# Kernel optimization log

Measured on AMD Instinct MI355X. Metric: run time of the kernel, lower is better.

## Reference

```python
import functools
import jax, jax.numpy as jnp
from jax import lax

D_MODEL = 1024
BATCH = 32
SEQ = 256
DEPTH = 4
DEC_BATCH = 2
DEC_SEQ = 1024
PAST_LEN = 256

GRID_W = 64
HEAD_DIM = 64
RWKV_HEADS = 4
NAT_HEADS = 4
HGRN_HEADS = 4
SWA_HEADS = 4
SWA_KV_HEADS = 2
RWKV_W = RWKV_HEADS * HEAD_DIM
NAT_W = NAT_HEADS * HEAD_DIM
HGRN_W = HGRN_HEADS * HEAD_DIM
SWA_W = SWA_HEADS * HEAD_DIM
SWA_KV_W = SWA_KV_HEADS * HEAD_DIM
D_MIX = RWKV_W + NAT_W + HGRN_W + SWA_W
RWKV_LORA_RANK = 64
RWKV_GATE_RANK = 128
RWKV_DECAY_SCALE = 0.6065306597126334
RWKV_LN_EPS = 64e-5
NAT_KH = 8
NAT_KW = 16
NAT_QCOLS = 16
NAT_KCOLS = 32
HGRN_CHUNK = 64
SWA_WINDOW = 128
SWA_BLOCK = 128
CTX_QBLOCK = 128
ROPE_BASE = 10000.0
FFN_HIDDEN = 4 * D_MODEL
NORM_EPS = 1e-6
MASK_VALUE = -1e30
N_MOD = 6
ATTN_SCALE = HEAD_DIM ** -0.5
IN_SPLITS = (RWKV_W, RWKV_W, RWKV_W, RWKV_GATE_RANK, RWKV_LORA_RANK, RWKV_LORA_RANK, RWKV_LORA_RANK, RWKV_LORA_RANK,
             NAT_W, NAT_W, NAT_W,
             HGRN_W, HGRN_W, HGRN_W, HGRN_W, HGRN_W,
             SWA_W, SWA_KV_W, SWA_KV_W)
D_IN = 3 * RWKV_W + RWKV_GATE_RANK + 4 * RWKV_LORA_RANK + 3 * NAT_W + 5 * HGRN_W + SWA_W + 2 * SWA_KV_W


def _rms(x, gain):
    xf = x.astype(jnp.float32)
    y = xf * lax.rsqrt(jnp.mean(xf * xf, axis=-1, keepdims=True) + NORM_EPS)
    return y.astype(x.dtype) * gain


def _modulation(cond, w, b):
    m = jax.nn.silu(cond) @ w + b
    return m.reshape(cond.shape[0], N_MOD, D_MODEL)


def _split_cols(p):
    cuts, acc = [], 0
    for s in IN_SPLITS[:-1]:
        acc += s
        cuts.append(acc)
    return jnp.split(p, cuts, axis=-1)


def _heads(x, n):
    return x.reshape(x.shape[0], x.shape[1], n, HEAD_DIM)


def _shift_lerp(x, mu):
    prev = jnp.pad(x[:, :-1], ((0, 0), (1, 0), (0, 0)))
    return x + (prev - x) * mu


def _axial_rope(x):
    T = x.shape[1]
    t = jnp.arange(T)
    row = (t // GRID_W).astype(jnp.float32)
    col = (t % GRID_W).astype(jnp.float32)
    half = HEAD_DIM // 2
    nf = half // 2
    inv = 1.0 / (ROPE_BASE ** (jnp.arange(nf, dtype=jnp.float32) / nf))

    def rot(xa, pos):
        ang = pos[:, None] * inv[None, :]
        cs = jnp.cos(ang)[None, :, None, :].astype(x.dtype)
        sn = jnp.sin(ang)[None, :, None, :].astype(x.dtype)
        x1, x2 = xa[..., :nf], xa[..., nf:]
        return jnp.concatenate([x1 * cs - x2 * sn, x2 * cs + x1 * sn], axis=-1)

    return jnp.concatenate([rot(x[..., :half], row), rot(x[..., half:], col)], axis=-1)


def _ctx_attention(q, k, v, sink):
    B, L, H, dh = q.shape
    KV = k.shape[2]
    G = H // KV
    nb = L // CTX_QBLOCK
    qb = jnp.moveaxis((q * ATTN_SCALE).reshape(B, nb, CTX_QBLOCK, KV, G, dh), 1, 0)

    def one_block(qi):
        s = jnp.einsum('bqkgd,blkd->bkgql', qi, k).astype(jnp.float32)
        if sink is not None:
            col = jnp.broadcast_to(sink.reshape(KV, G)[None, :, :, None, None].astype(jnp.float32), s.shape[:-1] + (1,))
            s = jnp.concatenate([s, col], axis=-1)
        p = jax.nn.softmax(s, axis=-1)[..., :L]
        return jnp.einsum('bkgql,blkd->bqkgd', p.astype(v.dtype), v)

    o = lax.map(one_block, qb)
    return jnp.moveaxis(o, 0, 1).reshape(B, L, H * dh)


def _nat_latent(q, k, v, ck, cv, rpb):
    B, T, H, dh = q.shape
    dt = q.dtype
    rows = T // GRID_W
    kh = min(NAT_KH, rows)
    ncb = GRID_W // NAT_QCOLS
    row_start = jnp.clip(jnp.arange(rows) - kh // 2, 0, rows - kh)
    row_idx = row_start[:, None] + jnp.arange(kh)[None, :]
    qcol = jnp.arange(GRID_W).reshape(ncb, NAT_QCOLS)
    win_start = jnp.clip(qcol - NAT_KW // 2, 0, GRID_W - NAT_KW)
    kcol_start = jnp.clip(jnp.arange(ncb) * NAT_QCOLS - NAT_KW // 2, 0, GRID_W - NAT_KCOLS)
    col_idx = kcol_start[:, None] + jnp.arange(NAT_KCOLS)[None, :]
    kc = col_idx[:, None, :]
    col_ok = (kc >= win_start[..., None]) & (kc < win_start[..., None] + NAT_KW)
    roff = row_idx - jnp.arange(rows)[:, None] + NAT_KH - 1
    coff = jnp.clip(kc - qcol[..., None], -(NAT_KW - 1), NAT_KW - 1) + NAT_KW - 1
    bias = rpb[:, roff[:, None, None, :, None], coff[None, :, :, None, :]].astype(jnp.float32)
    kg = k.reshape(B, rows, GRID_W, H, dh)
    vg = v.reshape(B, rows, GRID_W, H, dh)
    ri = row_idx[:, :, None, None]
    ci = col_idx[None, None, :, :]
    kb = kg[:, ri, ci]
    vb = vg[:, ri, ci]
    qg = (q * ATTN_SCALE).reshape(B, rows, ncb, NAT_QCOLS, H, dh)
    s_loc = jnp.einsum('brcqhd,brackhd->bhrcqak', qg, kb).astype(jnp.float32) + bias
    s_loc = jnp.where(col_ok[None, :, :, None, :], s_loc, MASK_VALUE)
    nloc = kh * NAT_KCOLS
    s_loc = s_loc.reshape(B, H, rows, ncb, NAT_QCOLS, nloc)
    s_ctx = jnp.einsum('brcqhd,blhd->bhrcql', qg, ck).astype(jnp.float32)
    p = jax.nn.softmax(jnp.concatenate([s_loc, s_ctx], axis=-1), axis=-1)
    p_loc = p[..., :nloc].reshape(B, H, rows, ncb, NAT_QCOLS, kh, NAT_KCOLS).astype(dt)
    p_ctx = p[..., nloc:].astype(dt)
    o = jnp.einsum('bhrcqak,brackhd->brcqhd', p_loc, vb) + jnp.einsum('bhrcql,blhd->brcqhd', p_ctx, cv)
    return o.reshape(B, T, H * dh)


def _swa_latent(q, k, v, ck, cv, sink):
    B, T, H, dh = q.shape
    dt = q.dtype
    KV = k.shape[2]
    G = H // KV
    L = ck.shape[1]
    nb = T // SWA_BLOCK
    pad = ((0, 0), (SWA_BLOCK, SWA_BLOCK), (0, 0), (0, 0))
    kp, vp = jnp.pad(k, pad), jnp.pad(v, pad)
    idx = jnp.arange(nb)[:, None] * SWA_BLOCK + jnp.arange(3 * SWA_BLOCK)[None, :]
    kb, vb = kp[:, idx], vp[:, idx]
    qb = (q * ATTN_SCALE).reshape(B, nb, SWA_BLOCK, KV, G, dh)
    qpos = jnp.arange(nb)[:, None] * SWA_BLOCK + jnp.arange(SWA_BLOCK)[None, :]
    kpos = (idx - SWA_BLOCK)[:, None, :]
    ok = (jnp.abs(kpos - qpos[:, :, None]) <= SWA_WINDOW) & (kpos >= 0) & (kpos < T)
    s_loc = jnp.einsum('bnqkgd,bnskd->bnkgqs', qb, kb).astype(jnp.float32)
    s_loc = jnp.where(ok[None, :, None, None], s_loc, MASK_VALUE)
    s_ctx = jnp.einsum('bnqkgd,blkd->bnkgql', qb, ck).astype(jnp.float32)
    s_sink = jnp.broadcast_to(sink.reshape(KV, G)[None, None, :, :, None, None].astype(jnp.float32), s_loc.shape[:-1] + (1,))
    p = jax.nn.softmax(jnp.concatenate([s_loc, s_ctx, s_sink], axis=-1), axis=-1)
    nloc = 3 * SWA_BLOCK
    o = (jnp.einsum('bnkgqs,bnskd->bnqkgd', p[..., :nloc].astype(dt), vb)
         + jnp.einsum('bnkgql,blkd->bnqkgd', p[..., nloc:nloc + L].astype(dt), cv))
    return o.reshape(B, T, H * dh)


def _rwkv_direction(r, k, v, wh, ah, mu_rkv, mu_lora, w0, w2, a0, a2, k_k, k_a, r_k, s0):
    B, T, _ = r.shape
    dt = r.dtype
    r = _shift_lerp(r, mu_rkv[0])
    k = _shift_lerp(k, mu_rkv[1])
    v = _shift_lerp(v, mu_rkv[2])
    wh = _shift_lerp(wh, mu_lora[0])
    ah = _shift_lerp(ah, mu_lora[1])
    log_w = -RWKV_DECAY_SCALE * jax.nn.sigmoid((w0 + jnp.tanh(wh) @ w2).astype(jnp.float32))
    a = jax.nn.sigmoid((a0 + ah @ a2).astype(jnp.float32))
    hd = lambda t: t.reshape(B, T, RWKV_HEADS, HEAD_DIM).astype(jnp.float32)
    r, k, v, w, a = hd(r), hd(k), hd(v), hd(jnp.exp(log_w)), hd(a)
    kk = k * k_k.reshape(RWKV_HEADS, HEAD_DIM)
    kk = kk / jnp.maximum(jnp.sqrt(jnp.sum(kk * kk, axis=-1, keepdims=True)), 1e-12)
    k = k * (1.0 + (a - 1.0) * k_a.reshape(RWKV_HEADS, HEAD_DIM))

    def step(S, inp):
        r_t, w_t, k_t, v_t, kk_t, a_t = inp
        sa = jnp.einsum('bhvk,bhk->bhv', S, -kk_t)
        S = S * w_t[:, :, None, :] + sa[..., None] * (kk_t * a_t)[:, :, None, :] + v_t[..., None] * k_t[:, :, None, :]
        return S, jnp.einsum('bhvk,bhk->bhv', S, r_t)

    tm = lambda t: jnp.moveaxis(t, 1, 0)
    s_fin, y = lax.scan(step, s0.astype(jnp.float32), (tm(r), tm(w), tm(k), tm(v), tm(kk), tm(a)))
    y = jnp.moveaxis(y, 0, 1)
    bonus = jnp.sum(r * k * r_k, axis=-1, keepdims=True) * v
    return y, bonus, s_fin.astype(dt)


def _rwkv_mixer(r, k, v, gh, whf, ahf, whb, ahb, lw, s_f, s_b):
    B, T, _ = r.shape
    dt = r.dtype

    def direction(d, r_, k_, v_, wh_, ah_, s0):
        return _rwkv_direction(r_, k_, v_, wh_, ah_, lw['rw_mu_rkv'][d], lw['rw_mu_lora'][d], lw['rw_w0'][d],
                               lw['rw_w2'][d], lw['rw_a0'][d], lw['rw_a2'][d], lw['rw_kk'], lw['rw_ka'],
                               lw['rw_rk'], s0)

    rev = lambda t: t[:, ::-1]
    yf, bf, sf = direction(0, r, k, v, whf, ahf, s_f)
    yb, bb, sb = direction(1, rev(r), rev(k), rev(v), rev(whb), rev(ahb), s_b)
    y = yf + rev(yb)
    mu = jnp.mean(y, axis=-1, keepdims=True)
    var = jnp.mean(jnp.square(y - mu), axis=-1, keepdims=True)
    y = ((y - mu) * lax.rsqrt(var + RWKV_LN_EPS)).reshape(B, T, RWKV_W) * lw['rw_lnx_w'] + lw['rw_lnx_b']
    y = y + (bf + rev(bb)).reshape(B, T, RWKV_W)
    g = jax.nn.sigmoid(gh) @ lw['rw_g2']
    return y.astype(dt) * g, sf, sb


def _hgrn_direction(q, v, f_raw, lb, s0):
    B, T, H, N = q.shape
# ... rest of the reference not shown
```

## Files before the change

### kernel.hip

```cpp
#include <hip/hip_runtime.h>
#include <hip/hip_cooperative_groups.h>
#include <cstdio>
#include <cstdint>
namespace cg = cooperative_groups;

#ifndef ONE_LAUNCH
#define ONE_LAUNCH 1
#endif
#define PROBE_KIND -1
#define PROBE_SUB 0

#define DEV __device__ __forceinline__
#define LAS __attribute__((address_space(3)))
typedef unsigned short bf16_t;
typedef short bf16x8 __attribute__((ext_vector_type(8)));
typedef float f32x16 __attribute__((ext_vector_type(16)));
typedef __bf16 bf2_t __attribute__((ext_vector_type(2)));
typedef float f2_t __attribute__((ext_vector_type(2)));

constexpr int D = 1024, DIN = 3712, FF = 4096, NCTX = 8192, MT = 10240;
constexpr int NPH = 38;
constexpr int DINP = 3840;
constexpr int C_R = 0, C_K = 256, C_V = 512, C_GH = 768, C_WHF = 896, C_WHB = 1024;
constexpr int C_NQ = 1152, C_NK = 1408, C_NV = 1664;
// ... 121 lines not shown
}

constexpr int NT_LAYER = 928 + 256 + 1024 + 1024;
struct TileDesc { const float* W; bf16_t* WT; int K, N, kt, nt; };
DEV TileDesc layer_tile_desc(const Params& p, int l, int j) {
  TileDesc d;
  if (j < 928) { d.W = p.in[I_WIN] + (size_t)l * D * DIN; d.WT = (bf16_t*)(p.ws + OFF_WIN) + (size_t)l * DINP * D; d.K = D; d.N = DIN; d.kt = j / 58; d.nt = j % 58; return d; }
  j -= 928;
  if (j < 256) { d.W = p.in[I_WOUT] + (size_t)l * D * D; d.WT = (bf16_t*)(p.ws + OFF_WOUT) + (size_t)l * D * D; d.K = D; d.N = D; d.kt = j / 16; d.nt = j % 16; return d; }
  j -= 256;
  if (j < 1024) { d.W = p.in[I_FW1] + (size_t)l * D * FF; d.WT = (bf16_t*)(p.ws + OFF_W1) + (size_t)l * FF * D; d.K = D; d.N = FF; d.kt = j / 64; d.nt = j % 64; return d; }
  j -= 1024;
  d.W = p.in[I_FW2] + (size_t)l * FF * D; d.WT = (bf16_t*)(p.ws + OFF_W2) + (size_t)l * D * FF; d.K = FF; d.N = D; d.kt = j / 16; d.nt = j % 16; return d;
}
DEV void tile_load(const TileDesc& d, float4 (&v)[4]) {
  const int t = tid();
#pragma unroll
  for (int i = 0; i < 4; ++i) v[i] = *(const float4*)(d.W + (size_t)(d.kt * 64 + (t >> 4) + 16 * i) * d.N + d.nt * 64 + (t & 15) * 4);
}
DEV void tile_store(const TileDesc& d, const float4 (&v)[4], char* lds) {
  bf16_t* s = (bf16_t*)lds;
  const int t = tid();
#pragma unroll
  for (int i = 0; i < 4; ++i) {
    const int k = (t >> 4) + 16 * i, n4 = (t & 15) * 4;
    s[(n4 + 0) * 72 + k] = f2bf(v[i].x); s[(n4 + 1) * 72 + k] = f2bf(v[i].y);
    s[(n4 + 2) * 72 + k] = f2bf(v[i].z); s[(n4 + 3) * 72 + k] = f2bf(v[i].w);
  }
  __syncthreads();
#pragma unroll
  for (int i = 0; i < 2; ++i) {
    const int n = (t >> 3) + 32 * i, kc = t & 7;
    const uint4 o = *(const uint4*)(s + n * 72 + kc * 8);
    *(uint4*)(d.WT + (size_t)(d.nt * 64 + n) * d.K + d.kt * 64 + kc * 8) = o;
  }
  __syncthreads();
}
DEV void layer_tiles(const Params& p, int l, int lo, int hi, int vb, int nvb, char* lds0) {
  const int hf = half_id(); char* lds = lds0 + hf * 65536;
  int it = lo + vb * 2 + hf;
  if (it >= hi) return;
  float4 vn[4];
  TileDesc dn = layer_tile_desc(p, l, it);
  tile_load(dn, vn);
  for (; it < hi; it += nvb * 2) {
    float4 vc[4] = {vn[0], vn[1], vn[2], vn[3]};
    const TileDesc dc = dn;
    if (it + nvb * 2 < hi) { dn = layer_tile_desc(p, l, it + nvb * 2); tile_load(dn, vn); }
    tile_store(dc, vc, lds);
  }
}

DEV void phase0(const Params& p, char* lds0) {
  const int hf = half_id(); char* lds = lds0 + hf * 65536;
  const int nitems = 386 + 4 + 20;
  for (int it = blockIdx.x * 2 + hf; it < nitems; it += gridDim.x * 2) {
    if (it < 384) { mod_item(p, it / 96, it % 96, lds); continue; }
    if (it == 384) { hglb_item(p); continue; }
    if (it == 385) continue;
    const int j = it - 386;
    if (j >= 4) {
      const int s = j - 4, n = tid();
      const float* src; bf16_t* dst; int KK;
      if (s < 8) { src = p.in[I_W2] + (size_t)s * 64 * 256; dst = (bf16_t*)(p.ws + OFF_W2T) + (size_t)s * 256 * 64; KK = 64; }
      else if (s < 16) { src = p.in[I_A2] + (size_t)(s - 8) * 64 * 256; dst = (bf16_t*)(p.ws + OFF_A2T) + (size_t)(s - 8) * 256 * 64; KK = 64; }
      else { src = p.in[I_G2] + (size_t)(s - 16) * 128 * 256; dst = (bf16_t*)(p.ws + OFF_G2T) + (size_t)(s - 16) * 256 * 128; KK = 128; }
      for (int k0 = 0; k0 < KK; k0 += 8) {
        float v[8];
#pragma unroll
        for (int e = 0; e < 8; ++e) v[e] = src[(size_t)(k0 + e) * 256 + n];
        uint4 o; o.x = pk2(v[0], v[1]); o.y = pk2(v[2], v[3]); o.z = pk2(v[4], v[5]); o.w = pk2(v[6], v[7]);
        *(uint4*)(dst + (size_t)n * KK + k0) = o;
      }
      continue;
    }
    {
      uint4* z = (uint4*)((bf16_t*)(p.ws + OFF_WIN) + ((size_t)j * DINP + DIN) * D);
      const int t = tid();
      for (int i = t; i < 128 * D * 2 / 16; i += 256) z[i] = make_uint4(0u, 0u, 0u, 0u);
    }
  }
  const int vb = ((int)blockIdx.x + (int)gridDim.x - 195 % (int)gridDim.x) % (int)gridDim.x;
  layer_tiles(p, 0, 0, NT_LAYER, vb, (int)gridDim.x, lds0);
}

constexpr int RPW = 5;
DEV void row_phase(const Params& p, int mode, int l) {
  const int lane = tid() & 63;
  const int nw = gridDim.x * 8;
  const float* MOD = (const float*)(p.ws + OFF_MOD);
  const float* NG = p.in[I_NORMG];
  const bf16_t* U = (const bf16_t*)(p.ws + OFF_U);
  bf16_t* H = (bf16_t*)(p.ws + OFF_H);
  bf16_t* X16 = (bf16_t*)(p.ws + OFF_X16);
  const bool has_next = !(mode == 2 && l == 3);
  const int ln = (mode == 0) ? 0 : (mode == 1 ? l : l + 1);
  const int gi = (mode == 1) ? 2 : 0, shi = (mode == 1) ? 3 : 0, sci = (mode == 1) ? 4 : 1;
  const float* ga = NG + (size_t)(l * 4 + (mode == 1 ? 1 : 3)) * 1024;
  const float* gb = NG + (size_t)((has_next ? ln : 0) * 4 + gi) * 1024;
  for (int rowa = blockIdx.x * 8 + half_id() * 4 + (tid() >> 6); rowa < MT; rowa += RPW * nw) {
    float4 x[RPW][4]; uint2 ub[RPW][4];
    int rows[RPW]; bool ok[RPW];
#pragma unroll
    for (int q = 0; q < RPW; ++q) {
      rows[q] = rowa + q * nw; ok[q] = rows[q] < MT;
      const int row = ok[q] ? rows[q] : rowa;
      if (mode == 0) {
        const float* src = row < NCTX ? p.in[I_XP] + (size_t)row * D : p.in[I_XS] + (size_t)(row - NCTX) * D;
#pragma unroll
        for (int i = 0; i < 4; ++i) x[q][i] = *(const float4*)(src + i * 256 + lane * 4);
      } else {
#pragma unroll
        for (int i = 0; i < 4; ++i) {
          const uint2 xb = *(const uint2*)(X16 + (size_t)row * D + i * 256 + lane * 4);
          x[q][i] = make_float4(bflo(xb.x), bfhi(xb.x), bflo(xb.y), bfhi(xb.y));
          ub[q][i] = *(const uint2*)(U + (size_t)row * D + i * 256 + lane * 4);
        }
      }
    }
#pragma unroll
    for (int q = 0; q < RPW; ++q) {
      const int row = ok[q] ? rows[q] : rowa;
      const int cond = row < NCTX ? 0 : 1 + ((row - NCTX) >> 10);
      if (mode != 0) {
        float4 u[4];
        float ss = 0;
#pragma unroll
        for (int i = 0; i < 4; ++i) {
          u[i] = make_float4(bflo(ub[q][i].x), bfhi(ub[q][i].x), bflo(ub[q][i].y), bfhi(ub[q][i].y));
          ss += u[i].x * u[i].x + u[i].y * u[i].y + u[i].z * u[i].z + u[i].w * u[i].w;
        }
        ss = wave_sum(ss);
        const float r = rsqrtf(ss * (1.0f / 1024.0f) + 1e-6f);
        const float* gate = MOD + (size_t)(l * 3 + cond) * 6144 + (mode == 1 ? 2 : 5) * 1024;
#pragma unroll
        for (int i = 0; i < 4; ++i) {
          const float4 g4 = *(const float4*)(gate + i * 256 + lane * 4);
          const float4 a4 = *(const float4*)(ga + i * 256 + lane * 4);
          x[q][i].x += g4.x * (u[i].x * r * a4.x); x[q][i].y += g4.y * (u[i].y * r * a4.y);
          x[q][i].z += g4.z * (u[i].z * r * a4.z); x[q][i].w += g4.w * (u[i].w * r * a4.w);
        }
      }
      if (ok[q]) {
        if (has_next) {
#pragma unroll
          for (int i = 0; i < 4; ++i) { uint2 o; o.x = pk2(x[q][i].x, x[q][i].y); o.y = pk2(x[q][i].z, x[q][i].w); *(uint2*)(X16 + (size_t)row * D + i * 256 + lane * 4) = o; }
        } else {
#pragma unroll
          for (int i = 0; i < 4; ++i) *(float4*)(p.out + (size_t)row * D + i * 256 + lane * 4) = x[q][i];
        }
      }
      if (has_next) {
        float ss = 0;
#pragma unroll
        for (int i = 0; i < 4; ++i) ss += x[q][i].x * x[q][i].x + x[q][i].y * x[q][i].y + x[q][i].z * x[q][i].z + x[q][i].w * x[q][i].w;
        ss = wave_sum(ss);
        const float r2 = rsqrtf(ss * (1.0f / 1024.0f) + 1e-6f);
        const float* sh = MOD + (size_t)(ln * 3 + cond) * 6144 + shi * 1024;
        const float* sc = MOD + (size_t)(ln * 3 + cond) * 6144 + sci * 1024;
        if (ok[q]) {
#pragma unroll
          for (int i = 0; i < 4; ++i) {
            const float4 g4 = *(const float4*)(gb + i * 256 + lane * 4);
            const float4 s4 = *(const float4*)(sc + i * 256 + lane * 4);
            const float4 h4 = *(const float4*)(sh + i * 256 + lane * 4);
            const float h0 = x[q][i].x * r2 * g4.x * (1.0f + s4.x) + h4.x;
// ... 78 lines not shown
    S.a_ready(cur);
    if constexpr (SP2) {
        PG8_STAGE(PG8_SB(0, 0), cB, voffB); PG8_STAGE(PG8_SB(0, 1), cB + hstep, voffB); PG8_STAGE(PG8_SA(0, 0), cA, voffA); PG8_STAGE(PG8_SA(0, 1), cA + hstep, voffA);
        if (wr == 1) PG8_BAR;
        PG8_WAIT_V(2); PG8_BAR;
        PG8_STAGE(PG8_SB(1, 0), cB + kstep, voffB); PG8_STAGE(PG8_SA(1, 0), cA + kstep, voffA); PG8_STAGE(PG8_SB(1, 1), cB + hstep + kstep, voffB);
        PG8_WAIT_V(6); PG8_BAR;
    } else {
        PG8_STAGE(PG8_SB(0, 0), cB, voffB); PG8_STAGE(PG8_SA(0, 0), cA, voffA); PG8_STAGE(PG8_SB(0, 1), cB + hstep, voffB); PG8_STAGE(PG8_SA(0, 1), cA + hstep, voffA);
        if (wr == 1) PG8_BAR;
        PG8_WAIT_V(4); PG8_BAR;
        PG8_STAGE(PG8_SB(1, 0), cB + kstep, voffB); PG8_STAGE(PG8_SA(1, 0), cA + kstep, voffA); PG8_STAGE(PG8_SB(1, 1), cB + hstep + kstep, voffB);
        PG8_WAIT_V(6); PG8_BAR;
    }
    for (;;) {
        const bool has_next = S.next(ui + 1, nxt);
        const char* nA = has_next ? (const char*)g.A + (size_t)nxt.pm * tstep : cA; const char* nB = has_next ? (const char*)g.Bt + (size_t)nxt.pn * tstep : cB;
        for (int t = 0; t < nt; t += 2) {
            const bool last = (t == nt - 2);
            const char* a1 = cA + (size_t)(t + 1) * kstep;
            const char* a2 = last ? nA : cA + (size_t)(t + 2) * kstep; const char* b2 = last ? nB : cB + (size_t)(t + 2) * kstep;
            const char* a3 = a2 + kstep; const char* b3 = b2 + kstep;
            if (last && has_next) S.a_ready(nxt);
            if constexpr (SP2) {
            PG8_LDB(B0, 0, 0); PG8_LDB(B1, 0, 1); PG8_SCHED; PG8_LDA(At, 0, 0); PG8_STAGE(PG8_SA(1, 1), a1 + hstep, voffA);
            PG8_WAIT_V(8); PG8_WAIT_L(0); PG8_BAR; PG8_MMA(0, 0, At, B0); PG8_MMA(0, 1, At, B1); PG8_BAR; PG8_SCHED;
            PG8_LDA(At, 0, 1); PG8_STAGE(PG8_SB(0, 0), b2, voffB); PG8_STAGE(PG8_SB(0, 1), b2 + hstep, voffB); PG8_STAGE(PG8_SA(0, 0), a2, voffA);
            PG8_WAIT_V(8); PG8_WAIT_L(0); PG8_BAR; PG8_MMA(1, 0, At, B0); PG8_MMA(1, 1, At, B1); PG8_BAR; PG8_SCHED;
            PG8_LDB(B0, 1, 0); PG8_LDB(B1, 1, 1); PG8_SCHED; PG8_LDA(At, 1, 0); PG8_STAGE(PG8_SA(0, 1), a2 + hstep, voffA);
            PG8_WAIT_V(8); PG8_WAIT_L(0); PG8_BAR; PG8_MMA(0, 0, At, B0); PG8_MMA(0, 1, At, B1); PG8_BAR; PG8_SCHED;
            PG8_LDA(At, 1, 1); PG8_STAGE(PG8_SB(1, 0), b3, voffB); PG8_STAGE(PG8_SB(1, 1), b3 + hstep, voffB); PG8_STAGE(PG8_SA(1, 0), a3, voffA);
            PG8_WAIT_V(8); PG8_WAIT_L(0); PG8_BAR; PG8_MMA(1, 0, At, B0); PG8_MMA(1, 1, At, B1); PG8_BAR; PG8_SCHED;
            } else {
            PG8_LDB(B0, 0, 0); PG8_SCHED; PG8_LDA(At, 0, 0); PG8_STAGE(PG8_SA(1, 1), a1 + hstep, voffA);
            PG8_WAIT_L(8); PG8_BAR; PG8_WAIT_L(0); PG8_MMA(0, 0, At, B0); PG8_BAR; PG8_SCHED;
            PG8_LDB(B1, 0, 1); PG8_STAGE(PG8_SB(0, 0), b2, voffB);
            PG8_BAR; PG8_WAIT_L(0); PG8_MMA(0, 1, At, B1); PG8_BAR;
            PG8_LDA(At, 0, 1); PG8_STAGE(PG8_SA(0, 0), a2, voffA);
            PG8_BAR; PG8_WAIT_L(0); PG8_MMA(1, 0, At, B0); PG8_BAR; PG8_SCHED;
            PG8_STAGE(PG8_SB(0, 1), b2 + hstep, voffB);
            PG8_WAIT_V(6); PG8_BAR; PG8_MMA(1, 1, At, B1); PG8_BAR;
            PG8_LDB(B0, 1, 0); PG8_SCHED; PG8_LDA(At, 1, 0); PG8_STAGE(PG8_SA(0, 1), a2 + hstep, voffA);
            PG8_WAIT_L(8); PG8_BAR; PG8_WAIT_L(0); PG8_MMA(0, 0, At, B0); PG8_BAR; PG8_SCHED;
            PG8_LDB(B1, 1, 1); PG8_STAGE(PG8_SB(1, 0), b3, voffB);
            PG8_BAR; PG8_WAIT_L(0); PG8_MMA(0, 1, At, B1); PG8_BAR;
            PG8_LDA(At, 1, 1); PG8_STAGE(PG8_SA(1, 0), a3, voffA);
            PG8_BAR; PG8_WAIT_L(0); PG8_MMA(1, 0, At, B0); PG8_BAR; PG8_SCHED;
            PG8_STAGE(PG8_SB(1, 1), b3 + hstep, voffB);
            PG8_WAIT_V(6); PG8_BAR; PG8_MMA(1, 1, At, B1); PG8_BAR;
            }
        }
        if constexpr (ALIGN_EPI) { if (wr == 0) PG8_BAR; }
        if constexpr (!Epi::AFTER_DRAIN) { E(acc, cur, wr, wc, fr, fq); S.done(cur); }
        if (!has_next) break;
#pragma unroll
        for (int a = 0; a < 2; ++a)
#pragma unroll
            for (int b = 0; b < 2; ++b)
#pragma unroll
                for (int m = 0; m < 4; ++m)
#pragma unroll
                    for (int n = 0; n < 2; ++n) acc[a][b][m][n] = (f32x4){0.f, 0.f, 0.f, 0.f};
        cur = nxt; cA = nA; cB = nB; ++ui;
        if constexpr (ALIGN_EPI) { if (wr == 1) PG8_BAR; }
    }
    PG8_WAIT_V(0);
    if constexpr (!ALIGN_EPI) { if (wr == 0) PG8_BAR; }
    PG8_BAR;
    if constexpr (Epi::AFTER_DRAIN) { E.fused(acc, cur, wr, wc, fr, fq, lds, wid, lane); S.done(cur); }
#undef PG8_SA
#undef PG8_SB
#undef PG8_STAGE
#undef PG8_LDA
#undef PG8_LDB
#undef PG8_MMA
#undef PG8_WAIT_V
#undef PG8_WAIT_L
#undef PG8_BAR
#undef PG8_SCHED
}
}

template <int MODE> struct EpiMK {
  static constexpr bool PERM = false, AFTER_DRAIN = false;
  const Params* pp; int l;
  DEV void operator()(const pg8::f32x4 (&acc)[2][2][4][2], const pg8::Unit& u, int wr, int wc, int fr, int fq) const {
    const Params& p = *pp;
#pragma unroll
    for (int ai = 0; ai < 2; ++ai)
#pragma unroll
      for (int m = 0; m < 4; ++m) {
        const int row = u.pm * 256 + ai * 128 + wr * 64 + m * 16 + fr;
#pragma unroll
        for (int bj = 0; bj < 2; ++bj)
#pragma unroll
          for (int n = 0; n < 2; ++n) {
            const int col = u.pn * 256 + bj * 128 + wc * 32 + n * 16 + fq * 4;
            const pg8::f32x4 v = acc[ai][bj][m][n];
            if (MODE == 0) {
              if (col < DIN) {
                uint2 o; o.x = pk2(v[0], v[1]); o.y = pk2(v[2], v[3]);
                *(uint2*)((bf16_t*)(p.ws + OFF_P) + (size_t)row * DIN + col) = o;
                if (row < NCTX) {
                  if (col >= C_NK && col < C_HQ) {
                    const int kv = col >= C_NV;
                    *(pg8::f32x4*)(p.out + O_NAT + (size_t)(((row >> 8) * 4 + l) * 2 + kv) * 65536 + (row & 255) * 256 + (col - (kv ? C_NV : C_NK))) = v;
                  } else if (col >= C_SK) {
                    const int kv = col >= C_SV;
                    *(pg8::f32x4*)(p.out + O_SWA + (size_t)(((row >> 8) * 4 + l) * 2 + kv) * 32768 + (row & 255) * 128 + (col - (kv ? C_SV : C_SK))) = v;
                  }
                }
              }
            } else if (MODE == 1) {
              uint2 o; o.x = pk2(v[0], v[1]); o.y = pk2(v[2], v[3]);
              *(uint2*)((bf16_t*)(p.ws + OFF_U) + (size_t)row * D + col) = o;
            } else {
              const float r0 = fmaxf(v[0], 0.f), r1 = fmaxf(v[1], 0.f), r2 = fmaxf(v[2], 0.f), r3 = fmaxf(v[3], 0.f);
              uint2 o; o.x = pk2(r0 * r0, r1 * r1); o.y = pk2(r2 * r2, r3 * r3);
              *(uint2*)((bf16_t*)(p.ws + OFF_HID) + (size_t)row * FF + col) = o;
            }
          }
      }
  }
};

template <int MODE>
DEV void gemm_run(const Params& p, int l, const bf16_t* A, const bf16_t* BT, int K, int N, char* lds) {
  pg8::Gemm g{A, BT, MT, N, K};
  pg8::StaticOrder S; S.init(MT, N, (int)gridDim.x, (int)blockIdx.x);
  EpiMK<MODE> E{&p, l};
  pg8::gemm_phase<EpiMK<MODE>, pg8::StaticOrder, true, true>((PG8_LAS unsigned char*)lds, g, S, E);
  if (MODE == 1 && l < 3 && (int)gridDim.x > 160 && (int)blockIdx.x >= 160) {
    if (K == D) layer_tiles(p, l + 1, 0, 640, (int)blockIdx.x - 160, (int)gridDim.x - 160, lds);
    else layer_tiles(p, l + 1, 640, NT_LAYER, (int)blockIdx.x - 160, (int)gridDim.x - 160, lds);
  }
}

constexpr int TOKT = 20;
DEV void prep_item(const Params& p, int l, int tile, char* lds) {
  const int t = tid(), r0 = tile * TOKT, c = t;
  bf16_t* sA = (bf16_t*)lds;
  float* swl = (float*)(lds + 32 * 136 * 2);
  float* sal = swl + TOKT * 256;
  const bf16_t* P = (const bf16_t*)(p.ws + OFF_P);
  bf16_t* PREP = (bf16_t*)(p.ws + OFF_PREP);
  bf16_t* BON = (bf16_t*)(p.ws + OFF_BONUS);
  for (int dir = 0; dir < 2; ++dir) {
    __syncthreads();
#pragma unroll
    for (int i = 0; i < TOKT / 2; ++i) {
      const int e = t + 256 * i, tk = e >> 7, j = e & 127, which = j >> 6, jj = j & 63;
      const int row = r0 + tk, prow = dir ? row + 1 : row - 1;
      const int tis = row < NCTX ? (row & 255) : ((row - NCTX) & 1023), Tm1 = row < NCTX ? 255 : 1023;
      const bool pv = dir ? (tis < Tm1) : (tis > 0);
      const int col = (dir ? C_WHB : C_WHF) + which * 64 + jj;
      const float cur = bf2f(P[(size_t)row * DIN + col]);
      const float prev = bf2f(P[(size_t)(pv ? prow : row) * DIN + col]) * (pv ? 1.f : 0.f);
      const float mu = p.in[I_MULORA][((l * 2 + dir) * 2 + which) * 64 + jj];
      const float val = cur + (prev - cur) * mu;
      sA[tk * 136 + j] = f2bf((which == 0) ? tanhf_(val) : val);
    }
    __syncthreads();
    {
      const int lane = t & 63, w = t >> 6, q = lane & 31, hh = lane >> 5;
#pragma unroll
      for (int mat = 0; mat < 2; ++mat) {
        bf16x8 af[4];
#pragma unroll
        for (int s = 0; s < 4; ++s) af[s] = *(const bf16x8*)(sA + q * 136 + mat * 64 + 16 * s + 8 * hh);
        const bf16_t* WT = (const bf16_t*)(p.ws + (mat ? OFF_A2T : OFF_W2T)) + (size_t)(l * 2 + dir) * 256 * 64;
        float* dst = mat ? sal : swl;
#pragma unroll
        for (int nt = 0; nt < 2; ++nt) {
          const int n = w * 64 + nt * 32 + q;
          f32x16 acc;
#pragma unroll
          for (int r = 0; r < 16; ++r) acc[r] = 0.f;
#pragma unroll
          for (int s = 0; s < 4; ++s) acc = MFMA32(af[s], *(const bf16x8*)(WT + (size_t)n * 64 + 16 * s + 8 * hh), acc);
#pragma unroll
          for (int r = 0; r < 8; ++r) dst[((r & 3) + 8 * (r >> 2) + 4 * hh) * 256 + n] = acc[r];
          if (hh == 0) {
#pragma unroll
            for (int r = 8; r < 12; ++r) dst[((r & 3) + 16) * 256 + n] = acc[r];
          }
        }
      }
    }
    __syncthreads();
    const float w0v = p.in[I_W0][(l * 2 + dir) * 256 + c], a0v = p.in[I_A0][(l * 2 + dir) * 256 + c];
    const float kkv = p.in[I_KK][l * 256 + c], kav = p.in[I_KA][l * 256 + c], rkv = p.in[I_RK][l * 256 + c];
    const float mur = p.in[I_MURKV][((l * 2 + dir) * 3 + 0) * 256 + c], muk = p.in[I_MURKV][((l * 2 + dir) * 3 + 1) * 256 + c],
                muv = p.in[I_MURKV][((l * 2 + dir) * 3 + 2) * 256 + c];
    bf16_t* pr = PREP + (size_t)dir * 6 * ARRF;
    for (int tb = 0; tb < TOKT; tb += 5) {
      float rc[5], kc[5], vc[5], rp[5], kq[5], vp[5], wlv[5], alv[5];
#pragma unroll
      for (int u = 0; u < 5; ++u) {
        const int tk = tb + u, row = r0 + tk, prow = dir ? row + 1 : row - 1;
        const int tis = row < NCTX ? (row & 255) : ((row - NCTX) & 1023), Tm1 = row < NCTX ? 255 : 1023;
        const bool pv = dir ? (tis < Tm1) : (tis > 0);
        const float pm = pv ? 1.f : 0.f;
        const bf16_t* pc = P + (size_t)row * DIN + c;
        const bf16_t* pp = P + (size_t)(pv ? prow : row) * DIN + c;
// ... 513 lines not shown
      const int d = dt * 32 + 8 * g4 + 4 * hh;
      uint2 o; o.x = pk2(oacc[dt][4 * g4] * scale, oacc[dt][4 * g4 + 1] * scale); o.y = pk2(oacc[dt][4 * g4 + 2] * scale, oacc[dt][4 * g4 + 3] * scale);
      *(uint2*)(Y + (size_t)qrow * D + ocol + d) = o;
    }
  __syncthreads();
}

DEV void post_item(const Params& p, int l, int tile, char* lds) {
  const int t = tid(), r0 = tile * TOKT, c = t;
  bf16_t* sA = (bf16_t*)lds;
  float* sgo = (float*)(lds + 32 * 136 * 2);
  const bf16_t* P = (const bf16_t*)(p.ws + OFF_P);
  bf16_t* Y = (bf16_t*)(p.ws + OFF_YMIX);
  const float* Y0 = (const float*)(p.ws + OFF_YDIR); const float* Y1 = Y0 + ARRF;
  const float* H0 = (const float*)(p.ws + OFF_HDIR); const float* H1 = H0 + ARRF;
  const bf16_t* BON = (const bf16_t*)(p.ws + OFF_BONUS);
  __syncthreads();
#pragma unroll
  for (int i = 0; i < TOKT / 2; ++i) {
    const int e = t + 256 * i, tk = e >> 7, j = e & 127;
    sA[tk * 136 + j] = f2bf(sigmoidf_(bf2f(P[(size_t)(r0 + tk) * DIN + C_GH + j])));
  }
  __syncthreads();
  {
    const int lane = t & 63, w = t >> 6, q = lane & 31, hh = lane >> 5;
    bf16x8 af[8];
#pragma unroll
    for (int s = 0; s < 8; ++s) af[s] = *(const bf16x8*)(sA + q * 136 + 16 * s + 8 * hh);
    const bf16_t* GT = (const bf16_t*)(p.ws + OFF_G2T) + (size_t)l * 256 * 128;
#pragma unroll
    for (int nt = 0; nt < 2; ++nt) {
      const int n = w * 64 + nt * 32 + q;
      f32x16 acc;
#pragma unroll
      for (int r = 0; r < 16; ++r) acc[r] = 0.f;
#pragma unroll
      for (int s = 0; s < 8; ++s) acc = MFMA32(af[s], *(const bf16x8*)(GT + (size_t)n * 128 + 16 * s + 8 * hh), acc);
#pragma unroll
      for (int r = 0; r < 8; ++r) sgo[((r & 3) + 8 * (r >> 2) + 4 * hh) * 256 + n] = acc[r];
      if (hh == 0) {
#pragma unroll
        for (int r = 8; r < 12; ++r) sgo[((r & 3) + 16) * 256 + n] = acc[r];
      }
    }
  }
  __syncthreads();
  const float lnw = p.in[I_LNW][l * 256 + c], lnb = p.in[I_LNB][l * 256 + c], hgn = p.in[I_HGN][l * 256 + c];
  for (int tb = 0; tb < TOKT; tb += 5) {
    float y[5], o[5], bn[5], gv[5], hg[5];
#pragma unroll
    for (int u = 0; u < 5; ++u) {
      const int row = r0 + tb + u;
      const size_t idx = (size_t)row * 256 + c;
      y[u] = Y0[idx] + Y1[idx]; o[u] = H0[idx] + H1[idx]; bn[u] = bf2f(BON[idx]);
      gv[u] = sgo[(tb + u) * 256 + c]; hg[u] = bf2f(P[(size_t)row * DIN + C_HG + c]);
    }
#pragma unroll
    for (int u = 0; u < 5; ++u) {
      const int row = r0 + tb + u;
      const float mu = wave_sum(y[u]) * (1.0f / 64.0f);
      const float dy = y[u] - mu;
      const float var = wave_sum(dy * dy) * (1.0f / 64.0f);
      const float yn = dy * rsqrtf(var + 64e-5f) * lnw + lnb + bn[u];
      Y[(size_t)row * D + c] = f2bf(yn * gv[u]);
      const float ms = wave_sum(o[u] * o[u]) * (1.0f / 64.0f);
      Y[(size_t)row * D + 512 + c] = f2bf(o[u] * rsqrtf(ms + 1e-6f) * hgn * sigmoidf_(hg[u]));
    }
  }
  __syncthreads();
}

constexpr int OFF_CTR_WORD = 3600;
DEV void mixer_phase(const Params& p, int l, char* lds0, volatile LAS unsigned* st, bool rerun) {
  const int hf = half_id(); char* lds = lds0 + hf * 65536;
  const int npairs = (256 + 512 + 512) / 2;
  unsigned* ctr = (unsigned*)(p.ws + OFF_BAR) + OFF_CTR_WORD + 64 * l + (rerun ? 32 : 0);
  for (;;) {
    if (threadIdx.x == 0) st[4] = __hip_atomic_fetch_add(ctr, 1u, __ATOMIC_RELAXED, __HIP_MEMORY_SCOPE_AGENT);
    __syncthreads();
    const int pair = (int)st[4];
    __syncthreads();
    if (pair >= npairs) break;
    const int it = pair * 2 + hf;
    const bool is_scan = it < 128 || (it >= 256 && it < 768);
    if (rerun && PROBE_SUB == 1 && !is_scan) continue;
    if (rerun && PROBE_SUB == 2 && is_scan) continue;
    if (rerun && PROBE_SUB == 3 && !(it < 128)) continue;
    if (rerun && PROBE_SUB == 4 && !(it >= 256 && it < 768)) continue;
    if (it < 128) {
      const int idx = it >> 1; const int seq = 32 + (idx >> 5), rem = idx & 31;
      if ((it & 1) == 0) rwkv_scan16(p, l, seq, rem >> 3, (rem >> 2) & 1, rem & 3, lds);
      else hgrn_scan16(p, l, seq, rem >> 3, (rem >> 2) & 1, rem & 3, lds);
    } else if (it < 192) attn_item<3>(p, l, it - 128, lds);
    else if (it < 256) attn_item<2>(p, l, it - 192, lds);
    else if (it < 768) {
      const int idx = (it - 256) & 255; const int seq = idx >> 3, rem = idx & 7;
      if (it < 512) rwkv_scan<2>(p, l, seq, rem >> 1, rem & 1, 0, lds);
      else hgrn_scan<2>(p, l, seq, rem >> 1, rem & 1, 0, lds);
    } else if (it < 1024) attn_item<0>(p, l, it - 768, lds);
    else attn_item<1>(p, l, it - 1024, lds);
  }
}

DEV void run_phase(const Params& p, int ph, char* lds, bool rerun, volatile LAS unsigned* st) {
  if (ph == 0) { phase0(p, lds); return; }
  if (ph == 1) { row_phase(p, 0, 0); return; }
  const int l = (ph - 2) / 9, s = (ph - 2) % 9;
  const bf16_t* H = (const bf16_t*)(p.ws + OFF_H);
  const int hf = half_id(); char* ldsh = lds + hf * 65536;
  switch (s) {
    case 0: gemm_run<0>(p, l, H, (const bf16_t*)(p.ws + OFF_WIN) + (size_t)l * DINP * D, D, DINP, lds); break;
    case 1:
      for (int it = blockIdx.x * 2 + hf; it < 512 + 32; it += gridDim.x * 2) { if (it < 512) prep_item(p, l, it, ldsh); else if (!rerun) rope_item(p, it - 512); }
      break;
    case 2: mixer_phase(p, l, lds, st, rerun); break;
    case 3: for (int it = blockIdx.x * 2 + hf; it < 512; it += gridDim.x * 2) post_item(p, l, it, ldsh); break;
    case 4: gemm_run<1>(p, l, (const bf16_t*)(p.ws + OFF_YMIX), (const bf16_t*)(p.ws + OFF_WOUT) + (size_t)l * D * D, D, D, lds); break;
    case 5: row_phase(p, 1, l); break;
    case 6: gemm_run<2>(p, l, H, (const bf16_t*)(p.ws + OFF_W1) + (size_t)l * FF * D, D, FF, lds); break;
    case 7: gemm_run<1>(p, l, (const bf16_t*)(p.ws + OFF_HID), (const bf16_t*)(p.ws + OFF_W2) + (size_t)l * D * FF, FF, D, lds); break;
    case 8: row_phase(p, 2, l); break;
  }
}

#define XB_TMO      128
#define XB_XCNT(j)  (256  + 64 * (j))
#define XB_XSUB(j)  (1280 + 64 * (j))
#define XB_XGEN(j)  (2304 + 64 * (j))
#define XB_TOP      3328
#define XB_TOPGEN   3392
#define XCD_BAR_WORDS 3456
#define XB_SPIN_CAP (1u << 18)
DEV unsigned xb_ld(unsigned* p) { return __hip_atomic_load(p, __ATOMIC_RELAXED, __HIP_MEMORY_SCOPE_AGENT); }
DEV unsigned xb_add(unsigned* p, unsigned v) { return __hip_atomic_fetch_add(p, v, __ATOMIC_RELAXED, __HIP_MEMORY_SCOPE_AGENT); }
DEV unsigned xb_xcc_id() { return (unsigned)__builtin_amdgcn_s_getreg((3 << 11) | 20) & 0xFu; }
#define XB_SPIN(cond, bar) do { unsigned _sp = 0; while (cond) { __builtin_amdgcn_s_sleep(1); \
    if ((++_sp & 255u) == 0u) { if (xb_ld(&(bar)[XB_TMO])) break; if (_sp > XB_SPIN_CAP) { atomicAdd(&(bar)[XB_TMO], 1u); break; } } } } while (0)
struct XcdBarrier { unsigned* bar; unsigned x; volatile LAS unsigned* st; };
DEV XcdBarrier xcd_barrier_post(unsigned* bar, volatile LAS unsigned* st) {
  XcdBarrier b; b.bar = bar; b.x = xb_xcc_id(); b.st = st;
  if (threadIdx.x == 0) (void)xb_add(&bar[XB_XCNT(b.x)], 1u);
  return b;
}
DEV void xcd_barrier_complete(unsigned* bar, unsigned x, unsigned& nloc, unsigned& nx) {
  const unsigned G = gridDim.x * gridDim.y * gridDim.z;
  unsigned sum, cnt, mine, sp = 0u;
  for (;;) {
    sum = 0u; cnt = 0u; mine = 0u;
#pragma unroll
    for (unsigned j = 0; j < 16; ++j) { const unsigned c = xb_ld(&bar[XB_XCNT(j)]); sum += c; cnt += (c > 0u) ? 1u : 0u; mine = (j == x) ? c : mine; }
    if (sum == G) break;
    __builtin_amdgcn_s_sleep(1);
    if ((++sp & 255u) == 0u) { if (xb_ld(&bar[XB_TMO])) break; if (sp > XB_SPIN_CAP) { atomicAdd(&bar[XB_TMO], 1u); break; } }
  }
  nloc = mine > 0u ? mine : 1u; nx = cnt > 0u ? cnt : 1u;
}
DEV void xcd_barrier(const XcdBarrier& b) {
  asm volatile("s_waitcnt vmcnt(0)" ::: "memory");
  __syncthreads();
  if (threadIdx.x == 0) {
    unsigned* bar = b.bar;
    { size_t zb_; asm volatile("s_mov_b64 %0, 0" : "=s"(zb_)); bar += zb_; }
    __builtin_amdgcn_s_waitcnt(0);
    unsigned nloc = b.st[0], nx = b.st[1];
    if (nloc == 0u) { xcd_barrier_complete(bar, b.x, nloc, nx); b.st[0] = nloc; b.st[1] = nx; }
    const unsigned old = xb_add(&bar[XB_XSUB(b.x)], 1u);
    const unsigned gen = old / nloc;
    if (old + 1u == (gen + 1u) * nloc) {
      __builtin_amdgcn_fence(__ATOMIC_RELEASE, "agent");
      asm volatile("s_waitcnt vmcnt(0)" ::: "memory");
      const unsigned og = xb_add(&bar[XB_TOP], 1u);
      const unsigned tg = og / nx;
      if (og + 1u == (tg + 1u) * nx) xb_add(&bar[XB_TOPGEN], 1u);
      else XB_SPIN(xb_ld(&bar[XB_TOPGEN]) == tg, bar);
      __builtin_amdgcn_fence(__ATOMIC_ACQUIRE, "agent");
      xb_add(&bar[XB_XGEN(b.x)], 1u);
      asm volatile("s_waitcnt vmcnt(0)" ::: "memory");
    } else {
      XB_SPIN(xb_ld(&bar[XB_XGEN(b.x)]) == gen, bar);
      __builtin_amdgcn_fence(__ATOMIC_ACQUIRE, "agent");
      asm volatile("s_waitcnt vmcnt(0)" ::: "memory");
    }
// ... 58 lines not shown
```

Before: 2.779 ms.

## Widen GEMM epilogue stores, reorder mixer work queue, pretile all layers on small grids

The GEMM epilogue now merges the two adjacent 16-column accumulator fragments into one 8-wide bf16 store (uint4) and sets PERM=true, so each lane owns contiguous columns. This cuts the number of global store instructions. The mixer work queue now pulls all scan items (context RWKV/HGRN scans) before the latent attention items, so long scans start first and the tail is better balanced. When the grid has 160 or fewer blocks, phase0 also prepares weight tiles for layers 1-3 up front, since the idle-block overlap path is absent at that size. The PERM change depends on the GEMM's column permutation matching the new column math, which is a correctness risk.

```diff
diff --git a/kernel.hip b/kernel.hip
--- a/kernel.hip
+++ b/kernel.hip
@@ -227,6 +227,7 @@
   }
   const int vb = ((int)blockIdx.x + (int)gridDim.x - 195 % (int)gridDim.x) % (int)gridDim.x;
   layer_tiles(p, 0, 0, NT_LAYER, vb, (int)gridDim.x, lds0);
+  if ((int)gridDim.x <= 160) { for (int ll = 1; ll < 4; ++ll) layer_tiles(p, ll, 0, NT_LAYER, (int)blockIdx.x, (int)gridDim.x, lds0); }
 }
 
 constexpr int RPW = 5;
@@ -471,7 +472,7 @@
 }
 
 template <int MODE> struct EpiMK {
-  static constexpr bool PERM = false, AFTER_DRAIN = false;
+  static constexpr bool PERM = true, AFTER_DRAIN = false;
   const Params* pp; int l;
   DEV void operator()(const pg8::f32x4 (&acc)[2][2][4][2], const pg8::Unit& u, int wr, int wc, int fr, int fq) const {
     const Params& p = *pp;
@@ -481,34 +482,36 @@
       for (int m = 0; m < 4; ++m) {
         const int row = u.pm * 256 + ai * 128 + wr * 64 + m * 16 + fr;
 #pragma unroll
-        for (int bj = 0; bj < 2; ++bj)
-#pragma unroll
-          for (int n = 0; n < 2; ++n) {
-            const int col = u.pn * 256 + bj * 128 + wc * 32 + n * 16 + fq * 4;
-            const pg8::f32x4 v = acc[ai][bj][m][n];
-            if (MODE == 0) {
-              if (col < DIN) {
-                uint2 o; o.x = pk2(v[0], v[1]); o.y = pk2(v[2], v[3]);
-                *(uint2*)((bf16_t*)(p.ws + OFF_P) + (size_t)row * DIN + col) = o;
-                if (row < NCTX) {
-                  if (col >= C_NK && col < C_HQ) {
-                    const int kv = col >= C_NV;
-                    *(pg8::f32x4*)(p.out + O_NAT + (size_t)(((row >> 8) * 4 + l) * 2 + kv) * 65536 + (row & 255) * 256 + (col - (kv ? C_NV : C_NK))) = v;
-                  } else if (col >= C_SK) {
-                    const int kv = col >= C_SV;
-                    *(pg8::f32x4*)(p.out + O_SWA + (size_t)(((row >> 8) * 4 + l) * 2 + kv) * 32768 + (row & 255) * 128 + (col - (kv ? C_SV : C_SK))) = v;
-                  }
+        for (int bj = 0; bj < 2; ++bj) {
+          const int col = u.pn * 256 + bj * 128 + wc * 32 + fq * 8;
+          const pg8::f32x4 v0 = acc[ai][bj][m][0], v1 = acc[ai][bj][m][1];
+          if (MODE == 0) {
+            if (col < DIN) {
+              uint4 o; o.x = pk2(v0[0], v0[1]); o.y = pk2(v0[2], v0[3]); o.z = pk2(v1[0], v1[1]); o.w = pk2(v1[2], v1[3]);
+              *(uint4*)((bf16_t*)(p.ws + OFF_P) + (size_t)row * DIN + col) = o;
+              if (row < NCTX) {
+                if (col >= C_NK && col < C_HQ) {
+                  const int kv = col >= C_NV;
+                  float* dst = p.out + O_NAT + (size_t)(((row >> 8) * 4 + l) * 2 + kv) * 65536 + (row & 255) * 256 + (col - (kv ? C_NV : C_NK));
+                  *(pg8::f32x4*)dst = v0; *(pg8::f32x4*)(dst + 4) = v1;
+                } else if (col >= C_SK) {
+                  const int kv = col >= C_SV;
+                  float* dst = p.out + O_SWA + (size_t)(((row >> 8) * 4 + l) * 2 + kv) * 32768 + (row & 255) * 128 + (col - (kv ? C_SV : C_SK));
+                  *(pg8::f32x4*)dst = v0; *(pg8::f32x4*)(dst + 4) = v1;
                 }
               }
-            } else if (MODE == 1) {
-              uint2 o; o.x = pk2(v[0], v[1]); o.y = pk2(v[2], v[3]);
-              *(uint2*)((bf16_t*)(p.ws + OFF_U) + (size_t)row * D + col) = o;
-            } else {
-              const float r0 = fmaxf(v[0], 0.f), r1 = fmaxf(v[1], 0.f), r2 = fmaxf(v[2], 0.f), r3 = fmaxf(v[3], 0.f);
-              uint2 o; o.x = pk2(r0 * r0, r1 * r1); o.y = pk2(r2 * r2, r3 * r3);
-              *(uint2*)((bf16_t*)(p.ws + OFF_HID) + (size_t)row * FF + col) = o;
             }
+          } else if (MODE == 1) {
+            uint4 o; o.x = pk2(v0[0], v0[1]); o.y = pk2(v0[2], v0[3]); o.z = pk2(v1[0], v1[1]); o.w = pk2(v1[2], v1[3]);
+            *(uint4*)((bf16_t*)(p.ws + OFF_U) + (size_t)row * D + col) = o;
+          } else {
+            float r[8];
+#pragma unroll
+            for (int e = 0; e < 4; ++e) { const float a = fmaxf(v0[e], 0.f), b2 = fmaxf(v1[e], 0.f); r[e] = a * a; r[4 + e] = b2 * b2; }
+            uint4 o; o.x = pk2(r[0], r[1]); o.y = pk2(r[2], r[3]); o.z = pk2(r[4], r[5]); o.w = pk2(r[6], r[7]);
+            *(uint4*)((bf16_t*)(p.ws + OFF_HID) + (size_t)row * FF + col) = o;
           }
+        }
       }
   }
 };
@@ -1188,22 +1191,22 @@
     __syncthreads();
     if (pair >= npairs) break;
     const int it = pair * 2 + hf;
-    const bool is_scan = it < 128 || (it >= 256 && it < 768);
+    const bool is_scan = it < 640;
     if (rerun && PROBE_SUB == 1 && !is_scan) continue;
     if (rerun && PROBE_SUB == 2 && is_scan) continue;
     if (rerun && PROBE_SUB == 3 && !(it < 128)) continue;
-    if (rerun && PROBE_SUB == 4 && !(it >= 256 && it < 768)) continue;
+    if (rerun && PROBE_SUB == 4 && !(it >= 128 && it < 640)) continue;
     if (it < 128) {
       const int idx = it >> 1; const int seq = 32 + (idx >> 5), rem = idx & 31;
       if ((it & 1) == 0) rwkv_scan16(p, l, seq, rem >> 3, (rem >> 2) & 1, rem & 3, lds);
       else hgrn_scan16(p, l, seq, rem >> 3, (rem >> 2) & 1, rem & 3, lds);
-    } else if (it < 192) attn_item<3>(p, l, it - 128, lds);
-    else if (it < 256) attn_item<2>(p, l, it - 192, lds);
-    else if (it < 768) {
-      const int idx = (it - 256) & 255; const int seq = idx >> 3, rem = idx & 7;
-      if (it < 512) rwkv_scan<2>(p, l, seq, rem >> 1, rem & 1, 0, lds);
+    } else if (it < 640) {
+      const int idx = (it - 128) & 255; const int seq = idx >> 3, rem = idx & 7;
+      if (it < 384) rwkv_scan<2>(p, l, seq, rem >> 1, rem & 1, 0, lds);
       else hgrn_scan<2>(p, l, seq, rem >> 1, rem & 1, 0, lds);
-    } else if (it < 1024) attn_item<0>(p, l, it - 768, lds);
+    } else if (it < 704) attn_item<3>(p, l, it - 640, lds);
+    else if (it < 768) attn_item<2>(p, l, it - 704, lds);
+    else if (it < 1024) attn_item<0>(p, l, it - 768, lds);
     else attn_item<1>(p, l, it - 1024, lds);
   }
 }
```

New measurement: 2.649 ms. 1.05x faster.
